# Performance work log

Measured on AMD Instinct MI355X. Metric: run time of the kernel, lower is better.

The kernel has to match this reference:

```python
import math
import jax, jax.numpy as jnp
from jax import lax

D_MODEL = 1024
BATCH = 8
SEQ = 2048
DEPTH = 1
DEC_BATCH = 16
DEC_SEQ = 32
PAST_LEN = 2048

CHUNK = 64
Q_BLOCK = 128
DA_HEADS = 8
DA_HD = 64
DA_V = 2 * DA_HD
LRU_W = D_MODEL
LRU_BLOCKS = 8
LRU_BW = LRU_W // LRU_BLOCKS
CONV_W = 4
LRU_C = 8.0
XA_HEADS = 4
XA_HD = 256
N_MEM = 256
N_BUCKETS = 32
MAX_DISTANCE = 128
D_FF = ((8 * D_MODEL + 3 * 256 - 1) // (3 * 256)) * 256
N_BRANCH = 3
EPS = 1e-6
DA_QK_W = DA_HEADS * 2 * DA_HD
DA_V_W = DA_HEADS * DA_V
XA_W = XA_HEADS * XA_HD
IN_SPLITS = (DA_QK_W, 2 * DA_QK_W, 2 * DA_QK_W + DA_V_W, 2 * DA_QK_W + DA_V_W + LRU_W, 2 * DA_QK_W + DA_V_W + 2 * LRU_W)
IN_W = 2 * DA_QK_W + DA_V_W + 2 * LRU_W + XA_W


def rms_norm(x, g):
    x32 = x.astype(jnp.float32)
    y = x32 * lax.rsqrt(jnp.mean(x32 * x32, axis=-1, keepdims=True) + EPS)
    return (y * g.astype(jnp.float32)).astype(x.dtype)


def rel_bucket(rel):
    half = N_BUCKETS // 2
    max_exact = half // 2
    n = jnp.abs(rel)
    nf = jnp.maximum(n, 1).astype(jnp.float32)
    large = max_exact + (jnp.log(nf / max_exact) / math.log(MAX_DISTANCE / max_exact) * (half - max_exact)).astype(jnp.int32)
    large = jnp.minimum(large, half - 1)
    return jnp.where(rel > 0, half, 0) + jnp.where(n < max_exact, n, large)


def rel_bias(q_pos, k_pos, rel_table):
    b = rel_bucket(k_pos[None, :] - q_pos[:, None])
    return jnp.moveaxis(rel_table[b], -1, 0).astype(jnp.float32)


def diff_attention(q, k, v, q_pos, k_pos, rel_table, lam, subln_g, lambda_init):
    logits = jnp.einsum("bqhcd,bkhcd->bhcqk", q, k).astype(jnp.float32) * (DA_HD ** -0.5)
    logits = logits + rel_bias(q_pos, k_pos, rel_table)[None, :, None]
    visible = (k_pos[None, :] // CHUNK) <= (q_pos[:, None] // CHUNK)
    logits = jnp.where(visible, logits, -1e30)
    p = jax.nn.softmax(logits, axis=-1)
    w = p[:, :, 0] - lam * p[:, :, 1]
    out = jnp.einsum("bhqk,bkhe->bqhe", w.astype(v.dtype), v)
    return rms_norm(out, subln_g) * (1.0 - lambda_init)


def blocked_queries(attend, q, q_pos):
    B, S = q.shape[:2]
    nb = S // Q_BLOCK
    qb = jnp.moveaxis(q.reshape((B, nb, Q_BLOCK) + q.shape[2:]), 1, 0)
    pb = q_pos.reshape(nb, Q_BLOCK)
    out = lax.map(lambda a: attend(a[0], a[1]), (qb, pb))
    return jnp.moveaxis(out, 0, 1).reshape((B, S) + out.shape[3:])


def lru_combine(left, right):
    a_l, b_l = left
    a_r, b_r = right
    return a_l * a_r, a_r * b_l + b_r


def rglru_branch(xb, gb, conv_state, h0, conv_w, conv_b, w_rg_a, b_rg_a, w_rg_x, b_rg_x, rg_lambda):
    B, S, _ = xb.shape
    xpad = jnp.concatenate([conv_state.astype(xb.dtype), xb], axis=1)
    xc = conv_b + sum(xpad[:, j:j + S] * conv_w[j] for j in range(CONV_W))
    new_conv = xpad[:, -(CONV_W - 1):]
    xh = xc.reshape(B, S, LRU_BLOCKS, LRU_BW)
    r = jax.nn.sigmoid((jnp.einsum("bsni,nij->bsnj", xh, w_rg_a).reshape(B, S, LRU_W) + b_rg_a).astype(jnp.float32))
    i = jax.nn.sigmoid((jnp.einsum("bsni,nij->bsnj", xh, w_rg_x).reshape(B, S, LRU_W) + b_rg_x).astype(jnp.float32))
    log_a = -LRU_C * r * jax.nn.softplus(-rg_lambda.astype(jnp.float32))
    a = jnp.exp(log_a)
    mult = jnp.sqrt(-jnp.expm1(2.0 * log_a))
    u = mult * (i * xc.astype(jnp.float32))
    u = u.at[:, 0].add(a[:, 0] * h0.astype(jnp.float32))
    _, h = lax.associative_scan(lru_combine, (a, u), axis=1)
    out = h.astype(xb.dtype) * jax.nn.gelu(gb)
    return out, new_conv, h[:, -1]


def memory_kv(mem, g, w_mem_kv):
    B, M, _ = mem.shape
    kv = (rms_norm(mem, g) @ w_mem_kv).reshape(B, M, 2, XA_HEADS, XA_HD)
    return kv[:, :, 0], kv[:, :, 1]


def cross_attention(q, mem_k, mem_v):
    logits = jnp.einsum("bqhd,bmhd->bhqm", q, mem_k).astype(jnp.float32) * (XA_HD ** -0.5)
    p = jax.nn.softmax(logits, axis=-1)
    return jnp.einsum("bhqm,bmhd->bqhd", p.astype(mem_v.dtype), mem_v)


def layer_forward(x, pos, past_k, past_v, past_pos, conv_state, h0, mem_k, mem_v, rel_table, lp, lambda_init):
    B, S, _ = x.shape
    h = rms_norm(x, lp["norm_mix"])
    q, k, v, xb, gb, qc = jnp.split(h @ lp["w_in"], IN_SPLITS, axis=-1)
    q = q.reshape(B, S, DA_HEADS, 2, DA_HD)
    k = k.reshape(B, S, DA_HEADS, 2, DA_HD)
    v = v.reshape(B, S, DA_HEADS, DA_V)
    if past_k is None:
        k_all, v_all, k_pos = k, v, pos
    else:
        k_all = jnp.concatenate([past_k.astype(k.dtype), k], axis=1)
        v_all = jnp.concatenate([past_v.astype(v.dtype), v], axis=1)
        k_pos = jnp.concatenate([past_pos, pos])
    lam = (jnp.exp(jnp.sum(lp["lambda_q1"] * lp["lambda_k1"]).astype(jnp.float32))
           - jnp.exp(jnp.sum(lp["lambda_q2"] * lp["lambda_k2"]).astype(jnp.float32)) + lambda_init)

    def attend(qq, pp):
        return diff_attention(qq, k_all, v_all, pp, k_pos, rel_table, lam, lp["subln_g"], lambda_init)

    if S > Q_BLOCK:
        a_out = blocked_queries(attend, q, pos)
    else:
        a_out = attend(q, pos)
    if conv_state is None:
        conv_state = jnp.zeros((B, CONV_W - 1, LRU_W), xb.dtype)
        h0 = jnp.zeros((B, LRU_W), jnp.float32)
    b_out, new_conv, h_last = rglru_branch(xb, gb, conv_state, h0, lp["conv_w"], lp["conv_b"], lp["w_rg_a"],
                                           lp["b_rg_a"], lp["w_rg_x"], lp["b_rg_x"], lp["rg_lambda"])
    c_out = cross_attention(qc.reshape(B, S, XA_HEADS, XA_HD), mem_k.astype(x.dtype), mem_v.astype(x.dtype))
    ya = a_out.reshape(B, S, DA_V_W) @ lp["w_proj_a"]
    yb = b_out @ lp["w_proj_b"]
    yc = c_out.reshape(B, S, XA_W) @ lp["w_proj_c"]
    gates = jax.nn.sigmoid((h @ lp["w_gate"] + lp["b_gate"]).astype(jnp.float32)).astype(x.dtype)
    gates = gates.reshape(B, S, N_BRANCH, D_MODEL)
    merged = gates[:, :, 0] * ya + gates[:, :, 1] * yb + gates[:, :, 2] * yc
    x = x + merged @ lp["w_out"]
    h2 = rms_norm(x, lp["norm_ffn"])
    g_ff, u_ff = jnp.split(h2 @ lp["w_ffn_in"], 2, axis=-1)
    x = x + (jax.nn.silu(g_ff) * u_ff) @ lp["w_ffn_out"]
    return x, k, v, new_conv, h_last


def setup_inputs(seed: int = 0) -> dict:
    key = jax.random.key(seed)
    ks = jax.random.split(key, 40)
    f32 = jnp.float32
    nrm = lambda i, shape, s: jax.random.normal(ks[i], shape, f32) * s
    gain = lambda i, shape: 1.0 + 0.05 * jax.random.normal(ks[i], shape, f32)
    u = jax.random.uniform(ks[39], (DEPTH, LRU_W), f32, 0.9, 0.999)
    s = u ** (1.0 / LRU_C)
    return {
        "x_prompt": nrm(0, (BATCH, SEQ, D_MODEL), 1.0),
        "x_sample": nrm(1, (DEC_BATCH, DEC_SEQ, D_MODEL), 1.0),
        "mem_prompt": nrm(2, (BATCH, N_MEM, D_MODEL), 1.0),
        "cache_k": nrm(3, (DEPTH, DEC_BATCH, PAST_LEN, DA_HEADS, 2, DA_HD), 1.0),
        "cache_v": nrm(4, (DEPTH, DEC_BATCH, PAST_LEN, DA_HEADS, DA_V), 1.0),
        "state_conv": nrm(5, (DEPTH, DEC_BATCH, CONV_W - 1, LRU_W), 1.0),
        "state_lru": nrm(6, (DEPTH, DEC_BATCH, LRU_W), 0.5),
        "cache_mem_k": nrm(7, (DEPTH, DEC_BATCH, N_MEM, XA_HEADS, XA_HD), 1.0),
        "cache_mem_v": nrm(8, (DEPTH, DEC_BATCH, N_MEM, XA_HEADS, XA_HD), 1.0),
        "rel_table": nrm(9, (N_BUCKETS, DA_HEADS), 0.5),
        "norm_mix": gain(10, (DEPTH, D_MODEL)),
        "w_in": nrm(11, (DEPTH, D_MODEL, IN_W), D_MODEL ** -0.5),
        "lambda_q1": nrm(12, (DEPTH, DA_HD), 0.1),
        "lambda_k1": nrm(13, (DEPTH, DA_HD), 0.1),
        "lambda_q2": nrm(14, (DEPTH, DA_HD), 0.1),
        "lambda_k2": nrm(15, (DEPTH, DA_HD), 0.1),
        "subln_g": gain(16, (DEPTH, DA_V)),
        "conv_w": nrm(17, (DEPTH, CONV_W, LRU_W), CONV_W ** -0.5),
        "conv_b": nrm(18, (DEPTH, LRU_W), 0.01),
        "w_rg_a": nrm(19, (DEPTH, LRU_BLOCKS, LRU_BW, LRU_BW), LRU_BW ** -0.5),
        "b_rg_a": nrm(20, (DEPTH, LRU_W), 0.01),
        "w_rg_x": nrm(21, (DEPTH, LRU_BLOCKS, LRU_BW, LRU_BW), LRU_BW ** -0.5),
        "b_rg_x": nrm(22, (DEPTH, LRU_W), 0.01),
        "rg_lambda": jnp.log(s / (1.0 - s)),
        "norm_mem": gain(23, (DEPTH, D_MODEL)),
        "w_mem_kv": nrm(24, (DEPTH, D_MODEL, 2 * XA_W), D_MODEL ** -0.5),
        "w_proj_a": nrm(25, (DEPTH, DA_V_W, D_MODEL), DA_V_W ** -0.5),
        "w_proj_b": nrm(26, (DEPTH, LRU_W, D_MODEL), LRU_W ** -0.5),
        "w_proj_c": nrm(27, (DEPTH, XA_W, D_MODEL), XA_W ** -0.5),
        "w_gate": nrm(28, (DEPTH, D_MODEL, N_BRANCH * D_MODEL), D_MODEL ** -0.5),
        "b_gate": nrm(29, (DEPTH, N_BRANCH * D_MODEL), 0.01),
        "w_out": nrm(30, (DEPTH, D_MODEL, D_MODEL), D_MODEL ** -0.5),
        "norm_ffn": gain(31, (DEPTH, D_MODEL)),
        "w_ffn_in": nrm(32, (DEPTH, D_MODEL, 2 * D_FF), D_MODEL ** -0.5),
        "w_ffn_out": nrm(33, (DEPTH, D_FF, D_MODEL), D_FF ** -0.5),
        "norm_final": gain(34, (D_MODEL,)),
    }


def reference(x_prompt, x_sample, mem_prompt, cache_k, cache_v, state_conv, state_lru, cache_mem_k, cache_mem_v,
              rel_table, norm_mix, w_in, lambda_q1, lambda_k1, lambda_q2, lambda_k2, subln_g, conv_w, conv_b,
              w_rg_a, b_rg_a, w_rg_x, b_rg_x, rg_lambda, norm_mem, w_mem_kv, w_proj_a, w_proj_b, w_proj_c,
              w_gate, b_gate, w_out, norm_ffn, w_ffn_in, w_ffn_out, norm_final):
    past_len = cache_k.shape[2]
    pos_p = jnp.arange(x_prompt.shape[1], dtype=jnp.int32)
    past_pos = jnp.arange(past_len, dtype=jnp.int32)
    pos_s = past_len + jnp.arange(x_sample.shape[1], dtype=jnp.int32)
    xp, xs = x_prompt, x_sample
    kp_l, vp_l, cp_l, hp_l, mkp_l, mvp_l = [], [], [], [], [], []
    ks_l, vs_l, cs_l, hs_l = [], [], [], []
    for l in range(DEPTH):
        lambda_init = 0.8 - 0.6 * math.exp(-0.3 * l)
        lp = dict(norm_mix=norm_mix[l], w_in=w_in[l], lambda_q1=lambda_q1[l], lambda_k1=lambda_k1[l],
                  lambda_q2=lambda_q2[l], lambda_k2=lambda_k2[l], subln_g=subln_g[l], conv_w=conv_w[l],
                  conv_b=conv_b[l], w_rg_a=w_rg_a[l], b_rg_a=b_rg_a[l], w_rg_x=w_rg_x[l], b_rg_x=b_rg_x[l],
                  rg_lambda=rg_lambda[l], w_proj_a=w_proj_a[l], w_proj_b=w_proj_b[l], w_proj_c=w_proj_c[l],
                  w_gate=w_gate[l], b_gate=b_gate[l], w_out=w_out[l], norm_ffn=norm_ffn[l],
                  w_ffn_in=w_ffn_in[l], w_ffn_out=w_ffn_out[l])
        mk, mv = memory_kv(mem_prompt, norm_mem[l], w_mem_kv[l])
# ... rest of the reference not shown
```

## Files before the change

kernel.hip:

```cpp
#include <hip/hip_runtime.h>
#include <cstdio>
#include <cstdint>

#ifndef MK_N_LAUNCHES
#define MK_N_LAUNCHES 1
#endif

#define LAS __attribute__((address_space(3)))
#define GAS __attribute__((address_space(1)))
typedef unsigned short bf16_t;
typedef short bf16x8 __attribute__((ext_vector_type(8)));
typedef short s16x4 __attribute__((ext_vector_type(4)));
typedef float f32x2 __attribute__((ext_vector_type(2)));
typedef float f32x4 __attribute__((ext_vector_type(4)));
typedef float f32x16 __attribute__((ext_vector_type(16)));
typedef unsigned u32x2 __attribute__((ext_vector_type(2)));
typedef unsigned u32x4 __attribute__((ext_vector_type(4)));
typedef __bf16 bf16x2_t __attribute__((ext_vector_type(2)));

constexpr int DM = 1024, TP = 16384, TS = 512, TT = TP + TS, TMEM = 2048, TALL = TT + TMEM;
constexpr int SEQ = 2048, NBATCH = 8, DSEQ = 32, DBATCH = 16, PAST = 2048;
constexpr int INW = 6144, GATEW = 3072, DFF = 2816;
constexpr float EPS = 1e-6f;
constexpr float LOG2E = 1.4426950408889634f;
// ... 193 lines not shown
            if (og + 1u == (tg + 1u) * nx) xb_add(&bar[XB_TOPGEN], 1u);
            else XB_SPIN(xb_ld(&bar[XB_TOPGEN]) == tg, bar);
            __builtin_amdgcn_fence(__ATOMIC_ACQUIRE, "agent");
            xb_add(&bar[XB_XGEN(b.x)], 1u);
            asm volatile("s_waitcnt vmcnt(0)" ::: "memory");
        } else {
            XB_SPIN(xb_ld(&bar[XB_XGEN(b.x)]) == gen, bar);
            __builtin_amdgcn_fence(__ATOMIC_ACQUIRE, "agent");
            asm volatile("s_waitcnt vmcnt(0)" ::: "memory");
        }
    }
    __syncthreads();
}

struct Args { const float* in[36]; float* out; unsigned char* ws; int ph_lo, ph_hi, li, pad; };
enum { I_XP = 0, I_XS, I_MEM, I_CK, I_CV, I_SCONV, I_SLRU, I_CMK, I_CMV, I_REL, I_NMIX, I_WIN, I_LQ1, I_LK1, I_LQ2, I_LK2, I_SUBG, I_CONVW, I_CONVB,
       I_WRGA, I_BRGA, I_WRGX, I_BRGX, I_RGL, I_NMEM, I_WMEM, I_WPA, I_WPB, I_WPC, I_WGATE, I_BGATE, I_WOUT, I_NFFN, I_WFI, I_WFO, I_NFIN };

__device__ __forceinline__ void transpose_item(const float* W, int K, int N, bf16_t* WT, int kb, int nb, int dst_row0, const float* kscale, LAS float* scr, int lane) {
    const int k0 = 64 * kb, n0 = 32 * nb;
#pragma unroll 8
    for (int i = 0; i < 32; ++i) { const int kk = 2 * i + (lane >> 5); scr[kk * 33 + (lane & 31)] = W[(size_t)(k0 + kk) * N + n0 + (lane & 31)]; }
    asm volatile("s_waitcnt lgkmcnt(0)" ::: "memory");
    const int c = lane & 7;
    float sc[8];
#pragma unroll
    for (int e = 0; e < 8; ++e) sc[e] = kscale ? kscale[k0 + 8 * c + e] : 1.0f;
#pragma unroll
    for (int j = 0; j < 4; ++j) { const int n = (lane >> 3) + 8 * j; const LAS float* s = scr + (8 * c) * 33 + n;
        u32x4 o; o.x = pk_bf16(s[0 * 33] * sc[0], s[1 * 33] * sc[1]); o.y = pk_bf16(s[2 * 33] * sc[2], s[3 * 33] * sc[3]);
        o.z = pk_bf16(s[4 * 33] * sc[4], s[5 * 33] * sc[5]); o.w = pk_bf16(s[6 * 33] * sc[6], s[7 * 33] * sc[7]);
        *(u32x4*)(WT + (size_t)(dst_row0 + n) * K + k0 + 8 * c) = o; }
    asm volatile("s_waitcnt lgkmcnt(0)" ::: "memory");
}
__device__ __forceinline__ void norm_row_bf16(const float* xrow, const float* gain, bf16_t* orow, int lane) {
    const f32x4* xr = (const f32x4*)xrow + lane; const f32x4* gr = (const f32x4*)gain + lane;
    f32x4 v[4]; float s = 0.f;
#pragma unroll
    for (int j = 0; j < 4; ++j) { v[j] = xr[64 * j]; s += (v[j].x * v[j].x + v[j].y * v[j].y) + (v[j].z * v[j].z + v[j].w * v[j].w); }
    const float rstd = 1.0f / sqrtf(wave_sum(s) * (1.0f / 1024.0f) + EPS);
    u32x2* o8 = (u32x2*)orow + lane;
#pragma unroll
    for (int j = 0; j < 4; ++j) { const f32x4 g = gr[64 * j]; u32x2 w; w.x = pk_bf16(v[j].x * rstd * g.x, v[j].y * rstd * g.y); w.y = pk_bf16(v[j].z * rstd * g.z, v[j].w * rstd * g.w); o8[64 * j] = w; }
}
__device__ __forceinline__ void p0_prologue(const Args& a, LAS unsigned char* lds, int gw, int NGW, int wave, int lane) {
    LAS float* scr = (LAS float*)(lds + wave * 16384);
    unsigned char* ws = a.ws;
    constexpr int I0 = 16 * 192, I1 = 16 * 96, I2 = 16 * 64, I3 = 16 * 32, I7 = 16 * 176, I8 = 44 * 32, I9 = 64;
    constexpr int NITEMS = I0 + I1 + I2 + 4 * I3 + I7 + I8 + 2 * I9;
    for (int it = gw; it < NITEMS; it += NGW) {
        int r = it;
        if (r < I0) { transpose_item(a.in[I_WIN], 1024, INW, (bf16_t*)(ws + WS_WCAT), r / 192, r % 192, 32 * (r % 192), nullptr, scr, lane); continue; } r -= I0;
        if (r < I1) { transpose_item(a.in[I_WGATE], 1024, GATEW, (bf16_t*)(ws + WS_WCAT), r / 96, r % 96, 6144 + 32 * (r % 96), nullptr, scr, lane); continue; } r -= I1;
        if (r < I2) { transpose_item(a.in[I_WMEM], 1024, 2048, (bf16_t*)(ws + WS_WCAT), r / 64, r % 64, 9216 + 32 * (r % 64), nullptr, scr, lane); continue; } r -= I2;
        if (r < I3) { transpose_item(a.in[I_WPA], 1024, 1024, (bf16_t*)(ws + WS_WP), r / 32, r % 32, 32 * (r % 32), nullptr, scr, lane); continue; } r -= I3;
        if (r < I3) { transpose_item(a.in[I_WPB], 1024, 1024, (bf16_t*)(ws + WS_WP), r / 32, r % 32, 1024 + 32 * (r % 32), nullptr, scr, lane); continue; } r -= I3;
        if (r < I3) { transpose_item(a.in[I_WPC], 1024, 1024, (bf16_t*)(ws + WS_WP), r / 32, r % 32, 2048 + 32 * (r % 32), nullptr, scr, lane); continue; } r -= I3;
        if (r < I3) { transpose_item(a.in[I_WOUT], 1024, 1024, (bf16_t*)(ws + WS_WO), r / 32, r % 32, 32 * (r % 32), nullptr, scr, lane); continue; } r -= I3;
        if (r < I7) { const int nb = r % 176, n0 = 32 * nb; const int ch0 = n0 < DFF ? n0 : n0 - DFF; const int dst = 256 * (ch0 / 128) + (n0 < DFF ? 0 : 128) + (ch0 % 128);
            transpose_item(a.in[I_WFI], 1024, 2 * DFF, (bf16_t*)(ws + WS_WFI), r / 176, nb, dst, a.in[I_NFFN], scr, lane); continue; } r -= I7;
// ... 204 lines not shown
    }
}
struct Fin3 { bf16_t* MG;
    __device__ __forceinline__ void operator()(int row, int col, f32x4 v, int) const { u32x2 w; w.x = pk_bf16(v[0], v[1]); w.y = pk_bf16(v[2], v[3]); *(u32x2*)(MG + (size_t)row * DM + col) = w; } };
struct Fin4 { const float* xs; float* X1; bf16_t* X1B; float* SS;
    __device__ __forceinline__ void operator()(int row, int col, f32x4 v, int ct) const {
        const f32x4 a = v + *(const f32x4*)(xs + (size_t)(row - TP) * DM + col);
        *(f32x4*)(X1 + (size_t)row * DM + col) = a; u32x2 w; w.x = pk_bf16(a[0], a[1]); w.y = pk_bf16(a[2], a[3]); *(u32x2*)(X1B + (size_t)row * DM + col) = w;
        float ss = (a[0] * a[0] + a[1] * a[1]) + (a[2] * a[2] + a[3] * a[3]);
        ss += __shfl_xor(ss, 1); ss += __shfl_xor(ss, 2); ss += __shfl_xor(ss, 4); ss += __shfl_xor(ss, 8);
        if ((threadIdx.x & 15) == 0) SS[(size_t)row * 16 + ct] = ss; } };
struct Fin6 { float* X1;
    __device__ __forceinline__ void operator()(int row, int col, f32x4 v, int) const { float* p = X1 + (size_t)row * DM + col; *(f32x4*)p = v + *(const f32x4*)p; } };

struct P2Ctx {
    const Args* a; LAS unsigned char* lds; int tid, lane, wid;
    const bf16_t *Q, *Kb, *Vb, *XB, *GG, *QC, *MK, *MV, *WRG; bf16_t *AO, *BO, *CO;
};
template <int NB>
__device__ __forceinline__ float softmax_step(f32x16 (&s)[NB], float& m, float& l) {
    float mx = s[0][0];
#pragma unroll
    for (int b = 0; b < NB; ++b)
#pragma unroll
        for (int r = 0; r < 16; ++r) mx = fmaxf(mx, s[b][r]);
    mx = fmaxf(mx, __shfl_xor(mx, 32));
    const float mn = fmaxf(m, mx), alpha = fexp2(m - mn);
    float ps = 0.f;
#pragma unroll
    for (int b = 0; b < NB; ++b)
#pragma unroll
        for (int r = 0; r < 16; ++r) { const float p = fexp2(s[b][r] - mn); s[b][r] = p; ps += p; }
    l = l * alpha + ps; m = mn;
    return alpha;
}
__device__ __forceinline__ bf16x8 pack_p(const f32x16& s, int h) {
    u32x4 w; w.x = pk_bf16(s[8 * h + 0], s[8 * h + 1]); w.y = pk_bf16(s[8 * h + 2], s[8 * h + 3]); w.z = pk_bf16(s[8 * h + 4], s[8 * h + 5]); w.w = pk_bf16(s[8 * h + 6], s[8 * h + 7]);
    return __builtin_bit_cast(bf16x8, w);
}
__device__ __forceinline__ bf16x8 v_frag(const LAS unsigned char* vimg, int ncb, int s, int cb, int lane) {
    const int hi = lane >> 5, g16 = (lane >> 4) & 1, i = lane & 15;
    const LAS unsigned char* p = vimg + ((2 * s) * ncb + cb) * 512 + (4 * hi + (i >> 2)) * 64 + g16 * 32 + (i & 3) * 8;
    const s16x4 lo = vtr(p), hv = vtr(p + ncb * 512);
    return (bf16x8){lo[0], lo[1], lo[2], lo[3], hv[0], hv[1], hv[2], hv[3]};
}
__device__ __forceinline__ void subln_store(f32x16 (&o)[4], const float* subg, bf16_t* dst  , int lane) {
    const int hi = lane >> 5;
    float ss = 0.f;
#pragma unroll
    for (int cb = 0; cb < 4; ++cb)
#pragma unroll
        for (int r = 0; r < 16; ++r) ss += o[cb][r] * o[cb][r];
    ss += __shfl_xor(ss, 32);
    const float rstd = (1.0f - LAMBDA_INIT) / sqrtf(ss * (1.0f / 128.0f) + EPS);
#pragma unroll
    for (int cb = 0; cb < 4; ++cb)
#pragma unroll
        for (int g = 0; g < 4; ++g) { const int dv0 = 32 * cb + 8 * g + 4 * hi; const f32x4 sg = *(const f32x4*)(subg + dv0);
            u32x2 w; w.x = pk_bf16(o[cb][4 * g + 0] * rstd * sg[0], o[cb][4 * g + 1] * rstd * sg[1]); w.y = pk_bf16(o[cb][4 * g + 2] * rstd * sg[2], o[cb][4 * g + 3] * rstd * sg[3]);
            *(u32x2*)(dst + dv0) = w; }
}

__device__ __forceinline__ void attnA_unit(const P2Ctx& C, int b, int h, int qb) {
    LAS unsigned char* lds = C.lds; const int tid = C.tid, lane = C.lane, wid = C.wid;
    const int comp = wid >> 2, qs = wid & 3, r32 = lane & 31, hi = lane >> 5;
    const int q0 = qb * 128, trow0 = b * SEQ;
    const int qpos = q0 + qs * 32 + r32; const size_t qrow = (size_t)(trow0 + qpos);
    const int qcw = (q0 + qs * 32) >> 6, ntw = qcw + 1, NT = 2 * qb + 2;
    const LAS float* lut = (const LAS float*)(lds + LUT_OFF) + h * 256;
    const float lam = *(const LAS float*)(lds + LAM_OFF);
    bf16x8 qf[4];
#pragma unroll
    for (int ds = 0; ds < 4; ++ds) qf[ds] = *(const bf16x8*)(C.Q + qrow * DM + h * 128 + comp * 64 + ds * 16 + hi * 8);
    u32x4 kreg[2], vreg[2];
    const int kkey = tid >> 3, kch = tid & 7;
#define A_ISSUE(kt) do { const size_t tr_ = (size_t)(trow0 + (kt) * 64); \
        kreg[0] = *(const u32x4*)(C.Kb + (tr_ + kkey) * DM + h * 128 + kch * 8); kreg[1] = *(const u32x4*)(C.Kb + (tr_ + kkey) * DM + h * 128 + 64 + kch * 8); \
        _Pragma("unroll") for (int i_ = 0; i_ < 2; ++i_) { const int idx_ = tid + 512 * i_; vreg[i_] = *(const u32x4*)(C.Vb + (tr_ + (idx_ >> 4)) * DM + h * 128 + (idx_ & 15) * 8); } } while (0)
#define A_WRITE(st) do { LAS unsigned char* sb_ = lds + (st) * 32768; \
        *(LAS u32x4*)(sb_ + kkey * 128 + ((kch ^ ((kkey >> 1) & 7)) << 4)) = kreg[0]; *(LAS u32x4*)(sb_ + 8192 + kkey * 128 + ((kch ^ ((kkey >> 1) & 7)) << 4)) = kreg[1]; \
        _Pragma("unroll") for (int i_ = 0; i_ < 2; ++i_) { const int idx_ = tid + 512 * i_, key_ = idx_ >> 4, ch_ = idx_ & 15; \
            *(LAS u32x4*)(sb_ + 16384 + ((key_ >> 3) * 4 + (ch_ >> 2)) * 512 + (key_ & 7) * 64 + (ch_ & 3) * 16) = vreg[i_]; } } while (0)
    f32x16 o[4];
#pragma unroll
    for (int cb = 0; cb < 4; ++cb)
#pragma unroll
        for (int r = 0; r < 16; ++r) o[cb][r] = 0.f;
    float m = -1e30f, l = 0.f;
    A_ISSUE(0); A_WRITE(0); __syncthreads();
    for (int kt = 0; kt < NT; ++kt) {
        if (kt + 1 < NT) A_ISSUE(kt + 1);
        if (kt < ntw) {
            const LAS unsigned char* sb = lds + (kt & 1) * 32768;
            const int relmax = kt * 64 + 63 - (q0 + qs * 32);
            const bool far = (relmax + 192 <= 0);
            f32x16 s[2];
            { const float c0 = far ? lut[0] : 0.f;
#pragma unroll
              for (int kb = 0; kb < 2; ++kb)
#pragma unroll
                  for (int r = 0; r < 16; ++r) s[kb][r] = c0; }
#pragma unroll
            for (int ds = 0; ds < 4; ++ds)
#pragma unroll
                for (int kb = 0; kb < 2; ++kb) { const int key = kb * 32 + r32, ch = 2 * ds + hi;
                    const bf16x8 kf = *(const LAS bf16x8*)(sb + comp * 8192 + key * 128 + ((ch ^ ((key >> 1) & 7)) << 4));
                    s[kb] = MFMA32(kf, qf[ds], s[kb]); }
            if (!far) {
#pragma unroll
                for (int kb = 0; kb < 2; ++kb)
#pragma unroll
                    for (int r = 0; r < 16; ++r) { const int rel = kt * 64 + kb * 32 + crow(r, hi) - qpos; const int idx = rel + 192 > 0 ? rel + 192 : 0; s[kb][r] += lut[idx]; }
            }
            const float alpha = softmax_step<2>(s, m, l);
#pragma unroll
            for (int cb = 0; cb < 4; ++cb)
#pragma unroll
                for (int r = 0; r < 16; ++r) o[cb][r] *= alpha;
            bf16x8 pf[4];
            pf[0] = pack_p(s[0], 0); pf[1] = pack_p(s[0], 1); pf[2] = pack_p(s[1], 0); pf[3] = pack_p(s[1], 1);
#pragma unroll
            for (int cb = 0; cb < 4; ++cb)
#pragma unroll
                for (int ks = 0; ks < 4; ++ks) o[cb] = MFMA32(v_frag(sb + 16384, 4, ks, cb, lane), pf[ks], o[cb]);
        }
        if (kt + 1 < NT) A_WRITE((kt + 1) & 1);
        __syncthreads();
    }
#undef A_ISSUE
#undef A_WRITE
    l += __shfl_xor(l, 32);
    const float inv = 1.0f / l;
    LAS float* X2 = (LAS float*)(lds + 65536);
    if (comp == 1) {
#pragma unroll
        for (int cb = 0; cb < 4; ++cb)
#pragma unroll
            for (int r = 0; r < 16; ++r) X2[((qs * 4 + cb) * 16 + r) * 64 + lane] = o[cb][r] * inv;
    }
    __syncthreads();
    if (comp == 0) {
#pragma unroll
        for (int cb = 0; cb < 4; ++cb)
#pragma unroll
            for (int r = 0; r < 16; ++r) o[cb][r] = o[cb][r] * inv - lam * X2[((qs * 4 + cb) * 16 + r) * 64 + lane];
// ... 181 lines not shown
        l += __shfl_xor(l, 32);
        const float inv = 1.0f / l;
        bf16_t* dst = C.CO + (trow0 + qs * 32 + r32) * DM + h * 256 + dvh * 128;
#pragma unroll
        for (int cb = 0; cb < 4; ++cb)
#pragma unroll
            for (int g = 0; g < 4; ++g) { const int dv0 = 32 * cb + 8 * g + 4 * hi;
                u32x2 w; w.x = pk_bf16(o[cb][4 * g + 0] * inv, o[cb][4 * g + 1] * inv); w.y = pk_bf16(o[cb][4 * g + 2] * inv, o[cb][4 * g + 3] * inv);
                *(u32x2*)(dst + dv0) = w; }
    }
    __syncthreads();
}

__device__ __forceinline__ void lru_unit(const P2Ctx& C, int sg, int n) {
    LAS unsigned char* lds = C.lds; const int tid = C.tid, lane = C.lane, wid = C.wid;
    const Args& a = *C.a;
    const bool smp = sg >= 8; const int b = smp ? sg - 8 : sg; const int S = smp ? DSEQ : SEQ; const size_t t0 = smp ? (size_t)(TP + b * DSEQ) : (size_t)(b * SEQ);
    LAS unsigned char* XC = lds;
    LAS float* AA = (LAS float*)(lds + 16384);
    LAS float* UU = (LAS float*)(lds + 49152);
    LAS float* SEG = (LAS float*)(lds + 81920);
    LAS float* CAR = (LAS float*)(lds + 86016);
    const int r32 = lane & 31, hi = lane >> 5, chb = wid & 3, tkb = wid >> 2;
    const int chl = chb * 32 + r32, chg = n * 128 + chl;
    const float ba = a.in[I_BRGA][chg], bx = a.in[I_BRGX][chg];
    const float sp8 = 8.0f * log1pf(expf(-a.in[I_RGL][chg]));
    const int cg = tid & 15;
    if (tid < 128) CAR[tid] = smp ? a.in[I_SLRU][b * 1024 + n * 128 + tid] : 0.f;
    const int nchunks = (S + 63) / 64;
    for (int ck = 0; ck < nchunks; ++ck) {
#pragma unroll
// ... 48 lines not shown
#pragma unroll
          for (int t = 0; t < 16; ++t) { const int tok = seg * 16 + t, tt = ck * 64 + tok; const float av = AA[tok * 128 + c], uv = UU[tok * 128 + c]; hv = av * hv + uv;
              if (tt < S) { const size_t off = (t0 + tt) * DM + n * 128 + c; const float gg = bf2f(C.GG[off]);
                  C.BO[off] = (bf16_t)(pk_bf16(hv * gg, 0.f) & 0xffffu); } }
          __syncthreads();
          if (seg == 3) CAR[c] = hv; }
    }
    __syncthreads();
    if (tid < 128) a.out[(smp ? O_HS : O_HP) + (size_t)b * 1024 + n * 128 + tid] = CAR[tid];
    __syncthreads();
}


__device__ __forceinline__ void lru_unit_p(const P2Ctx& C, int b, int n, int chq) {
    LAS unsigned char* lds = C.lds; const int tid = C.tid, lane = C.lane, wid = C.wid;
    const Args& a = *C.a;
    const size_t t0 = (size_t)(b * SEQ);
    LAS unsigned char* XC = lds;
    LAS float* AA = (LAS float*)(lds + 65536);
    LAS float* UU = (LAS float*)(lds + 98304);
    LAS float* SEG = (LAS float*)(lds + EXTRA_OFF + 9216);
    LAS float* CAR = (LAS float*)(lds + EXTRA_OFF + 13312);
    const int r32 = lane & 31, hi = lane >> 5;
    const int chl = chq * 32 + r32, chg = n * 128 + chl;
    const bf16_t* wpa = C.WRG + ((size_t)n * 128 + chl) * 128 + hi * 8; const bf16_t* wpx = wpa + (size_t)8 * 128 * 128;
    const float ba = a.in[I_BRGA][chg], bx = a.in[I_BRGX][chg];
    const float sp8 = 8.0f * log1pf(expf(-a.in[I_RGL][chg]));
    const int cg = tid & 15, run = tid >> 4;
    if (tid < 32) CAR[tid] = 0.f;
    for (int ck = 0; ck < 8; ++ck) {
        { float cw[4][8], cb8[8];
// ... 56 lines not shown
          for (int s = 0; s < seg; ++s) hin = SEG[(s * 32 + c) * 2] * hin + SEG[(s * 32 + c) * 2 + 1];
          float hv = hin;
#pragma unroll
          for (int t = 0; t < 16; ++t) { const int tok = seg * 16 + t; const float av = AA[tok * 32 + c], uv = UU[tok * 32 + c]; hv = av * hv + uv;
              C.BO[off0 + (size_t)t * DM] = (bf16_t)(pk_bf16(hv * bf2f(gg[t]), 0.f) & 0xffffu); }
          __syncthreads();
          if (seg == 15) CAR[c] = hv; }
    }
    __syncthreads();
    if (tid < 32) a.out[O_HP + (size_t)b * 1024 + n * 128 + chq * 32 + tid] = CAR[tid];
    __syncthreads();
}

constexpr int P2_N_LRU_P = 256, P2_N_B = 128, P2_N_A = 1024, P2_N_CP = 512, P2_N_CS = 64, P2_N_LRU_S = 128;
constexpr int P2_NITEMS = P2_N_LRU_P + P2_N_B + P2_N_A + P2_N_CP + P2_N_CS + P2_N_LRU_S;
__device__ __forceinline__ void p2_mixers(const Args& a, LAS unsigned char* lds, int tid, int lane, int wid, int rep) {
    unsigned char* ws0 = a.ws;
    { LAS float* lut = (LAS float*)(lds + LUT_OFF);
      for (int e = tid; e < 8 * 256; e += 512) { const int h = e >> 8, rel = (e & 255) - 192; const int nn = rel < 0 ? -rel : rel;
          int bk = nn < 8 ? nn : (nn >= 91 ? 15 : nn >= 64 ? 14 : nn >= 46 ? 13 : nn >= 32 ? 12 : nn >= 23 ? 11 : nn >= 16 ? 10 : nn >= 12 ? 9 : 8);
          if (rel > 0) bk += 16;
          lut[e] = a.in[I_REL][bk * 8 + h] * LOG2E; }
      if (tid < 64) { float d1 = a.in[I_LQ1][tid] * a.in[I_LK1][tid], d2 = a.in[I_LQ2][tid] * a.in[I_LK2][tid]; d1 = wave_sum(d1); d2 = wave_sum(d2);
          if (tid == 0) *(LAS float*)(lds + LAM_OFF) = expf(d1) - expf(d2) + LAMBDA_INIT; } }
    __syncthreads();
    unsigned* queue = (unsigned*)(ws0 + WS_CTL) + CW_QUEUE + 64 * rep;
    volatile LAS unsigned* slot = (volatile LAS unsigned*)(lds + MISC_OFF + 64);
    for (;;) {
        if (tid == 0) *slot = __hip_atomic_fetch_add(queue, 1u, __ATOMIC_RELAXED, __HIP_MEMORY_SCOPE_AGENT);
        __syncthreads();
        int it = (int)*slot;
        __syncthreads();
        if (it >= P2_NITEMS) break;
        int tid_ = tid; asm volatile("" : "+v"(tid_));
        unsigned char* ws = ws0; asm volatile("" : "+s"(ws));
        P2Ctx C; C.a = &a; C.lds = lds; C.tid = tid_; C.lane = tid_ & 63; C.wid = __builtin_amdgcn_readfirstlane(tid_ >> 6);
        C.Q = (const bf16_t*)(ws + WS_Q); C.Kb = (const bf16_t*)(ws + WS_K); C.Vb = (const bf16_t*)(ws + WS_V); C.XB = (const bf16_t*)(ws + WS_XB); C.GG = (const bf16_t*)(ws + WS_GG);
        C.QC = (const bf16_t*)(ws + WS_QC); C.MK = (const bf16_t*)(ws + WS_MK); C.MV = (const bf16_t*)(ws + WS_MV); C.WRG = (const bf16_t*)(ws + WS_WRG);
        C.AO = (bf16_t*)(ws + WS_AO); C.BO = (bf16_t*)(ws + WS_BO); C.CO = (bf16_t*)(ws + WS_CO);
#ifndef UNIT_MASK
#define UNIT_MASK 0xFF
#endif
#ifndef DUPU
#define DUPU 0
#endif
        if (it < P2_N_LRU_P) { if (UNIT_MASK & 1) lru_unit_p(C, it >> 5, (it >> 2) & 7, it & 3); if (DUPU & 1) lru_unit_p(C, it >> 5, (it >> 2) & 7, it & 3); continue; } it -= P2_N_LRU_P;
        if (it < P2_N_B) { if (UNIT_MASK & 2) attnB_unit(C, it >> 3, it & 7); if (DUPU & 2) attnB_unit(C, it >> 3, it & 7); continue; } it -= P2_N_B;
        if (it < P2_N_A) { const int qb = 15 - (it >> 6), bh = it & 63; if (UNIT_MASK & 4) attnA_unit(C, bh >> 3, bh & 7, qb); if (DUPU & 4) attnA_unit(C, bh >> 3, bh & 7, qb); continue; } it -= P2_N_A;
        if (it < P2_N_CP) { const int qblk = it & 15, bh = it >> 4; if (UNIT_MASK & 8) attnC_unit<false>(C, bh >> 2, bh & 3, qblk); if (DUPU & 8) attnC_unit<false>(C, bh >> 2, bh & 3, qblk); continue; } it -= P2_N_CP;
        if (it < P2_N_CS) { if (UNIT_MASK & 16) attnC_unit<true>(C, it >> 2, it & 3, 0); continue; } it -= P2_N_CS;
        if (UNIT_MASK & 1) lru_unit(C, 8 + (it >> 3), it & 7);
    }
}

__device__ __forceinline__ void p7_final(const Args& a, int gw, int NGW, int lane) {
    const float* X2 = (const float*)(a.ws + WS_X1);
    const f32x4* gr = (const f32x4*)a.in[I_NFIN] + lane;
    for (int mrow = gw; mrow < TT; mrow += NGW) {
        const f32x4* xr = (const f32x4*)(X2 + (size_t)mrow * DM) + lane;
        f32x4 v[4]; float s = 0.f;
#pragma unroll
        for (int j = 0; j < 4; ++j) { v[j] = xr[64 * j]; s += (v[j].x * v[j].x + v[j].y * v[j].y) + (v[j].z * v[j].z + v[j].w * v[j].w); }
        const float rstd = 1.0f / sqrtf(wave_sum(s) * (1.0f / 1024.0f) + EPS);
        f32x4* o = (f32x4*)(a.out + (mrow < TP ? O_YP + (size_t)mrow * DM : O_YS + (size_t)(mrow - TP) * DM)) + lane;
#pragma unroll
        for (int j = 0; j < 4; ++j) { const f32x4 g = gr[64 * j]; o[64 * j] = v[j] * rstd * g; }
    }
}

constexpr int N_PHASES = 8;
__global__ void __launch_bounds__(NWAVES * 64, 2) fwd_kernel(Args args) {
    __shared__ __attribute__((aligned(16))) unsigned char lds_raw[LDS_BYTES];
    LAS unsigned char* lds = (LAS unsigned char*)lds_raw;
    const int tid = threadIdx.x, lane = tid & 63, wave = __builtin_amdgcn_readfirstlane(tid >> 6);
    const int G = gridDim.x, bx = blockIdx.x;
    const int vcu = (G % 8 == 0) ? (bx % 8) * (G / 8) + bx / 8 : bx;
    const int gw = vcu * NWAVES + wave, NGW = G * NWAVES;
    unsigned char* ws = args.ws;
    unsigned* ctl = (unsigned*)(ws + WS_CTL);
    for (int u = tid; u < (LDS_BYTES - EXTRA_OFF) / 4; u += NWAVES * 64) ((LAS unsigned*)(lds + EXTRA_OFF))[u] = 0u;
    __syncthreads();
    XcdBarrier bar; bar.bar = ctl + CW_BAR; bar.x = 0; bar.st = nullptr;
    if (MK_N_LAUNCHES == 1) bar = xcd_barrier_post(ctl + CW_BAR, (volatile LAS unsigned*)(lds + MISC_OFF + 32));
    const int lo = args.ph_lo, hi = args.ph_hi;
#ifndef PH_MASK
#define PH_MASK 0xFF
#endif
#define IN(k) (((PH_MASK >> (k)) & 1) && lo <= (k) && (k) < hi)
#define SEAM(k) do { if (IN(k) && IN((k) + 1)) xcd_barrier(bar); } while (0)

#ifndef DUP_MASK
#define DUP_MASK 0
#endif
#define PHASE(k, ...) do { if (IN(k)) { { const int rep_ = 0; (void)rep_; __VA_ARGS__ } if ((DUP_MASK >> (k)) & 1) { xcd_barrier(bar); { const int rep_ = 1; (void)rep_; __VA_ARGS__ } } } SEAM(k); } while (0)

    PHASE(0, p0_prologue(args, lds, gw, NGW, wave, lane); );
    PHASE(1,
        Sched1 S{(const char*)(ws + WS_XN), (const char*)(ws + WS_WCAT), G, bx};
        Epi1 E{(bf16_t*)(ws + WS_Q), (bf16_t*)(ws + WS_K), (bf16_t*)(ws + WS_V), (bf16_t*)(ws + WS_XB), (bf16_t*)(ws + WS_GG), (bf16_t*)(ws + WS_QC), (bf16_t*)(ws + WS_G),
               (bf16_t*)(ws + WS_MK), (bf16_t*)(ws + WS_MV), args.out, args.in[I_BGATE]};
        pg8::gemm_phase(lds, 1024, S, E); );
    PHASE(2, p2_mixers(args, lds, tid, lane, wave, rep_); );
    PHASE(3,
        Sched2 S{(const char*)(ws + WS_AO), (const char*)(ws + WS_BO), (const char*)(ws + WS_CO), (const char*)(ws + WS_WP), G, bx};
        Epi2 E{(const bf16_t*)(ws + WS_G), (bf16_t*)(ws + WS_MG)};
        pg8::gemm_phase(lds, 1024, S, E);
        Fin3 F{(bf16_t*)(ws + WS_MG)};
        tail_gemm<3>(lds, (const bf16_t*)(ws + WS_AO), (const bf16_t*)(ws + WS_BO), (const bf16_t*)(ws + WS_CO), (const bf16_t*)(ws + WS_WP), 1024, (const bf16_t*)(ws + WS_G), F, G, bx); );
    PHASE(4,
// ... 42 lines not shown
```

Measured before the change: 1.362 ms.

## Pipeline attention-A K/V loads via direct global-to-LDS DMA with lazy softmax rescale

Attention-A units now copy K/V tiles straight from global memory into a 4-stage LDS ring with global_load_lds, prefetching two tiles ahead. This replaces register staging and the per-tile __syncthreads with vmcnt waits plus barriers. The softmax only rescales the running max when a tile's scores exceed a threshold (lazy rescale), and one wave group defers its P·V matmul by one tile so it overlaps the other group's QK work. Kernel arguments are also re-read through the kernarg segment pointer to ease scalar register pressure. The risks are numerical drift from the lazy max, higher LDS use, and a schedule that depends on fragile waitcnt counts.

```diff
diff --git a/kernel.hip b/kernel.hip
--- a/kernel.hip
+++ b/kernel.hip
@@ -231,6 +231,8 @@
 }
 
 struct Args { const float* in[36]; float* out; unsigned char* ws; int ph_lo, ph_hi, li, pad; };
+typedef const __attribute__((address_space(4))) Args CArgs;
+#define KARGS() ({ CArgs* p_ = (CArgs*)__builtin_amdgcn_kernarg_segment_ptr(); asm volatile("" : "+s"(p_)); p_; })
 enum { I_XP = 0, I_XS, I_MEM, I_CK, I_CV, I_SCONV, I_SLRU, I_CMK, I_CMV, I_REL, I_NMIX, I_WIN, I_LQ1, I_LK1, I_LQ2, I_LK2, I_SUBG, I_CONVW, I_CONVB,
        I_WRGA, I_BRGA, I_WRGX, I_BRGX, I_RGL, I_NMEM, I_WMEM, I_WPA, I_WPB, I_WPC, I_WGATE, I_BGATE, I_WOUT, I_NFFN, I_WFI, I_WFO, I_NFIN };
 
@@ -260,7 +262,7 @@
 #pragma unroll
     for (int j = 0; j < 4; ++j) { const f32x4 g = gr[64 * j]; u32x2 w; w.x = pk_bf16(v[j].x * rstd * g.x, v[j].y * rstd * g.y); w.y = pk_bf16(v[j].z * rstd * g.z, v[j].w * rstd * g.w); o8[64 * j] = w; }
 }
-__device__ __forceinline__ void p0_prologue(const Args& a, LAS unsigned char* lds, int gw, int NGW, int wave, int lane) {
+__device__ __forceinline__ void p0_prologue(CArgs& a, LAS unsigned char* lds, int gw, int NGW, int wave, int lane) {
     LAS float* scr = (LAS float*)(lds + wave * 16384);
     unsigned char* ws = a.ws;
     constexpr int I0 = 16 * 192, I1 = 16 * 96, I2 = 16 * 64, I3 = 16 * 32, I7 = 16 * 176, I8 = 44 * 32, I9 = 64;
@@ -495,7 +497,7 @@
     __device__ __forceinline__ void operator()(int row, int col, f32x4 v, int) const { float* p = X1 + (size_t)row * DM + col; *(f32x4*)p = v + *(const f32x4*)p; } };
 
 struct P2Ctx {
-    const Args* a; LAS unsigned char* lds; int tid, lane, wid;
+    CArgs* a; LAS unsigned char* lds; int tid, lane, wid;
     const bf16_t *Q, *Kb, *Vb, *XB, *GG, *QC, *MK, *MV, *WRG; bf16_t *AO, *BO, *CO;
 };
 template <int NB>
@@ -525,6 +527,20 @@
     const s16x4 lo = vtr(p), hv = vtr(p + ncb * 512);
     return (bf16x8){lo[0], lo[1], lo[2], lo[3], hv[0], hv[1], hv[2], hv[3]};
 }
+template <int NCB>
+__device__ __forceinline__ void v_frags_asm(const LAS unsigned char* vimg, int cb, int lane, bf16x8 (&vf)[4]) {
+    const int hi = lane >> 5, g16 = (lane >> 4) & 1, i = lane & 15;
+    const unsigned a = (unsigned)(unsigned long long)(vimg + cb * 512 + (4 * hi + (i >> 2)) * 64 + g16 * 32 + (i & 3) * 8);
+    s16x4 lo[4], hv[4];
+#define VTR_(dst, off) asm volatile("ds_read_b64_tr_b16 %0, %1 offset:%2" : "=&v"(dst) : "v"(a), "i"(off) : "memory")
+    VTR_(lo[0], 0 * NCB * 512); VTR_(hv[0], 1 * NCB * 512); VTR_(lo[1], 2 * NCB * 512); VTR_(hv[1], 3 * NCB * 512);
+    VTR_(lo[2], 4 * NCB * 512); VTR_(hv[2], 5 * NCB * 512); VTR_(lo[3], 6 * NCB * 512); VTR_(hv[3], 7 * NCB * 512);
+#undef VTR_
+    asm volatile("s_waitcnt lgkmcnt(0)" : "+v"(lo[0]), "+v"(hv[0]), "+v"(lo[1]), "+v"(hv[1]), "+v"(lo[2]), "+v"(hv[2]), "+v"(lo[3]), "+v"(hv[3]) :: "memory");
+    __builtin_amdgcn_sched_barrier(0);
+#pragma unroll
+    for (int ks = 0; ks < 4; ++ks) vf[ks] = (bf16x8){lo[ks][0], lo[ks][1], lo[ks][2], lo[ks][3], hv[ks][0], hv[ks][1], hv[ks][2], hv[ks][3]};
+}
 __device__ __forceinline__ void subln_store(f32x16 (&o)[4], const float* subg, bf16_t* dst  , int lane) {
     const int hi = lane >> 5;
     float ss = 0.f;
@@ -542,8 +558,9 @@
             *(u32x2*)(dst + dv0) = w; }
 }
 
+constexpr float ATHR = 8.0f;
 __device__ __forceinline__ void attnA_unit(const P2Ctx& C, int b, int h, int qb) {
-    LAS unsigned char* lds = C.lds; const int tid = C.tid, lane = C.lane, wid = C.wid;
+    LAS unsigned char* lds = C.lds; const int lane = C.lane, wid = C.wid;
     const int comp = wid >> 2, qs = wid & 3, r32 = lane & 31, hi = lane >> 5;
     const int q0 = qb * 128, trow0 = b * SEQ;
     const int qpos = q0 + qs * 32 + r32; const size_t qrow = (size_t)(trow0 + qpos);
@@ -553,63 +570,92 @@
     bf16x8 qf[4];
 #pragma unroll
     for (int ds = 0; ds < 4; ++ds) qf[ds] = *(const bf16x8*)(C.Q + qrow * DM + h * 128 + comp * 64 + ds * 16 + hi * 8);
-    u32x4 kreg[2], vreg[2];
-    const int kkey = tid >> 3, kch = tid & 7;
-#define A_ISSUE(kt) do { const size_t tr_ = (size_t)(trow0 + (kt) * 64); \
-        kreg[0] = *(const u32x4*)(C.Kb + (tr_ + kkey) * DM + h * 128 + kch * 8); kreg[1] = *(const u32x4*)(C.Kb + (tr_ + kkey) * DM + h * 128 + 64 + kch * 8); \
-        _Pragma("unroll") for (int i_ = 0; i_ < 2; ++i_) { const int idx_ = tid + 512 * i_; vreg[i_] = *(const u32x4*)(C.Vb + (tr_ + (idx_ >> 4)) * DM + h * 128 + (idx_ & 15) * 8); } } while (0)
-#define A_WRITE(st) do { LAS unsigned char* sb_ = lds + (st) * 32768; \
-        *(LAS u32x4*)(sb_ + kkey * 128 + ((kch ^ ((kkey >> 1) & 7)) << 4)) = kreg[0]; *(LAS u32x4*)(sb_ + 8192 + kkey * 128 + ((kch ^ ((kkey >> 1) & 7)) << 4)) = kreg[1]; \
-        _Pragma("unroll") for (int i_ = 0; i_ < 2; ++i_) { const int idx_ = tid + 512 * i_, key_ = idx_ >> 4, ch_ = idx_ & 15; \
-            *(LAS u32x4*)(sb_ + 16384 + ((key_ >> 3) * 4 + (ch_ >> 2)) * 512 + (key_ & 7) * 64 + (ch_ & 3) * 16) = vreg[i_]; } } while (0)
+    const int kkey = 8 * wid + (lane >> 3), kchs = (lane & 7) ^ ((kkey >> 1) & 7);
+    const bf16_t* ksrc = C.Kb + ((size_t)trow0 + kkey) * DM + h * 128 + kchs * 8;
+    const bf16_t* vsrc[2];
+#pragma unroll
+    for (int i = 0; i < 2; ++i) { const int p = 2 * wid + i, kg = p >> 1, cbv = 2 * (p & 1) + (lane >> 5), vkey = kg * 8 + ((lane >> 2) & 7), vch = cbv * 4 + (lane & 3);
+        vsrc[i] = C.Vb + ((size_t)trow0 + vkey) * DM + h * 128 + vch * 8; }
+#define A_DMA(kt) do { LAS unsigned char* sb_ = lds + ((kt) & 3) * 32768; const size_t go_ = (size_t)(kt) * 64 * DM; \
+        __builtin_amdgcn_global_load_lds((const unsigned*)(ksrc + go_), (LAS unsigned*)(sb_ + wid * 1024), 16, 0, 0); \
+        __builtin_amdgcn_global_load_lds((const unsigned*)(ksrc + go_ + 64), (LAS unsigned*)(sb_ + 8192 + wid * 1024), 16, 0, 0); \
+        __builtin_amdgcn_global_load_lds((const unsigned*)(vsrc[0] + go_), (LAS unsigned*)(sb_ + 16384 + (2 * wid) * 1024), 16, 0, 0); \
+        __builtin_amdgcn_global_load_lds((const unsigned*)(vsrc[1] + go_), (LAS unsigned*)(sb_ + 16384 + (2 * wid + 1) * 1024), 16, 0, 0); } while (0)
+#define A_WAITBAR(ahead) do { if ((ahead) >= 2) asm volatile("s_waitcnt vmcnt(8)" ::: "memory"); else if ((ahead) == 1) asm volatile("s_waitcnt vmcnt(4)" ::: "memory"); else asm volatile("s_waitcnt vmcnt(0)" ::: "memory"); \
+        __builtin_amdgcn_s_barrier(); asm volatile("" ::: "memory"); } while (0)
     f32x16 o[4];
 #pragma unroll
     for (int cb = 0; cb < 4; ++cb)
 #pragma unroll
         for (int r = 0; r < 16; ++r) o[cb][r] = 0.f;
-    float m = -1e30f, l = 0.f;
-    A_ISSUE(0); A_WRITE(0); __syncthreads();
+    float mhat = 0.f, l = 0.f;
+    bf16x8 pf[4];
+#pragma unroll
+    for (int i = 0; i < 4; ++i) pf[i] = (bf16x8){0, 0, 0, 0, 0, 0, 0, 0};
+#define A_PV(kt) do { const LAS unsigned char* vimg_ = lds + ((kt) & 3) * 32768 + 16384; \
+        _Pragma("unroll") for (int cb = 0; cb < 4; ++cb) { bf16x8 vf[4]; v_frags_asm<4>(vimg_, cb, lane, vf); \
+            _Pragma("unroll") for (int ks = 0; ks < 4; ++ks) o[cb] = MFMA32(vf[ks], pf[ks], o[cb]); } } while (0)
+    A_DMA(0); A_DMA(1);
+    A_WAITBAR(1);
     for (int kt = 0; kt < NT; ++kt) {
-        if (kt + 1 < NT) A_ISSUE(kt + 1);
+        if (kt + 2 < NT) A_DMA(kt + 2);
+        if (comp == 1 && kt >= 1 && kt - 1 < ntw) A_PV(kt - 1);
         if (kt < ntw) {
-            const LAS unsigned char* sb = lds + (kt & 1) * 32768;
+            const LAS unsigned char* sb = lds + (kt & 3) * 32768;
+            const LAS unsigned char* kb = sb + comp * 8192;
             const int relmax = kt * 64 + 63 - (q0 + qs * 32);
             const bool far = (relmax + 192 <= 0);
             f32x16 s[2];
-            { const float c0 = far ? lut[0] : 0.f;
-#pragma unroll
-              for (int kb = 0; kb < 2; ++kb)
-#pragma unroll
-                  for (int r = 0; r < 16; ++r) s[kb][r] = c0; }
+            { const float c0 = (far ? lut[0] : 0.f) - mhat;
+#pragma unroll
+              for (int kb2 = 0; kb2 < 2; ++kb2)
+#pragma unroll
+                  for (int r = 0; r < 16; ++r) s[kb2][r] = c0; }
 #pragma unroll
             for (int ds = 0; ds < 4; ++ds)
 #pragma unroll
-                for (int kb = 0; kb < 2; ++kb) { const int key = kb * 32 + r32, ch = 2 * ds + hi;
-                    const bf16x8 kf = *(const LAS bf16x8*)(sb + comp * 8192 + key * 128 + ((ch ^ ((key >> 1) & 7)) << 4));
-                    s[kb] = MFMA32(kf, qf[ds], s[kb]); }
+                for (int kb2 = 0; kb2 < 2; ++kb2) { const int key = kb2 * 32 + r32, ch = 2 * ds + hi;
+                    const bf16x8 kf = *(const LAS bf16x8*)(kb + key * 128 + ((ch ^ ((key >> 1) & 7)) << 4));
+                    s[kb2] = MFMA32(kf, qf[ds], s[kb2]); }
             if (!far) {
 #pragma unroll
-                for (int kb = 0; kb < 2; ++kb)
-#pragma unroll
-                    for (int r = 0; r < 16; ++r) { const int rel = kt * 64 + kb * 32 + crow(r, hi) - qpos; const int idx = rel + 192 > 0 ? rel + 192 : 0; s[kb][r] += lut[idx]; }
+                for (int kb2 = 0; kb2 < 2; ++kb2)
+#pragma unroll
+                    for (int r = 0; r < 16; ++r) { const int rel = kt * 64 + kb2 * 32 + crow(r, hi) - qpos; const int idx = rel + 192 > 0 ? rel + 192 : 0; s[kb2][r] += lut[idx]; }
             }
-            const float alpha = softmax_step<2>(s, m, l);
-#pragma unroll
-            for (int cb = 0; cb < 4; ++cb)
-#pragma unroll
-                for (int r = 0; r < 16; ++r) o[cb][r] *= alpha;
-            bf16x8 pf[4];
+            float mx = fmaxf(s[0][0], s[1][0]);
+#pragma unroll
+            for (int r = 1; r < 16; ++r) mx = fmaxf(fmaxf(mx, s[0][r]), s[1][r]);
+            mx = fmaxf(mx, __shfl_xor(mx, 32));
+            if (kt == 0 || __any(mx > ATHR)) {
+                const float dl = kt == 0 ? mx : fmaxf(mx, 0.f);
+                mhat += dl;
+                const float f = kt == 0 ? 1.0f : fexp2(-dl); l *= f;
+#pragma unroll
+                for (int kb2 = 0; kb2 < 2; ++kb2)
+#pragma unroll
+                    for (int r = 0; r < 16; ++r) s[kb2][r] -= dl;
+#pragma unroll
+                for (int cb = 0; cb < 4; ++cb)
+#pragma unroll
+                    for (int r = 0; r < 16; ++r) o[cb][r] *= f;
+            }
+            float ps = 0.f;
+#pragma unroll
+            for (int kb2 = 0; kb2 < 2; ++kb2)
+#pragma unroll
+                for (int r = 0; r < 16; ++r) { const float p = fexp2(s[kb2][r]); s[kb2][r] = p; ps += p; }
+            l += ps;
             pf[0] = pack_p(s[0], 0); pf[1] = pack_p(s[0], 1); pf[2] = pack_p(s[1], 0); pf[3] = pack_p(s[1], 1);
-#pragma unroll
-            for (int cb = 0; cb < 4; ++cb)
-#pragma unroll
-                for (int ks = 0; ks < 4; ++ks) o[cb] = MFMA32(v_frag(sb + 16384, 4, ks, cb, lane), pf[ks], o[cb]);
+            if (comp == 0) A_PV(kt);
         }
-        if (kt + 1 < NT) A_WRITE((kt + 1) & 1);
-        __syncthreads();
-    }
-#undef A_ISSUE
-#undef A_WRITE
+        { const int lastt = NT - 1 < kt + 2 ? NT - 1 : kt + 2; const int ahead = lastt - (kt + 1); A_WAITBAR(ahead); }
+    }
+    if (comp == 1 && NT - 1 < ntw) A_PV(NT - 1);
+    __syncthreads();
+#undef A_DMA
+#undef A_WAITBAR
+#undef A_PV
     l += __shfl_xor(l, 32);
     const float inv = 1.0f / l;
     LAS float* X2 = (LAS float*)(lds + 65536);
@@ -821,7 +867,7 @@
 
 __device__ __forceinline__ void lru_unit(const P2Ctx& C, int sg, int n) {
     LAS unsigned char* lds = C.lds; const int tid = C.tid, lane = C.lane, wid = C.wid;
-    const Args& a = *C.a;
+    CArgs& a = *C.a;
     const bool smp = sg >= 8; const int b = smp ? sg - 8 : sg; const int S = smp ? DSEQ : SEQ; const size_t t0 = smp ? (size_t)(TP + b * DSEQ) : (size_t)(b * SEQ);
     LAS unsigned char* XC = lds;
     LAS float* AA = (LAS float*)(lds + 16384);
@@ -900,7 +946,7 @@
 
 __device__ __forceinline__ void lru_unit_p(const P2Ctx& C, int b, int n, int chq) {
     LAS unsigned char* lds = C.lds; const int tid = C.tid, lane = C.lane, wid = C.wid;
-    const Args& a = *C.a;
+    CArgs& a = *C.a;
     const size_t t0 = (size_t)(b * SEQ);
     LAS unsigned char* XC = lds;
     LAS float* AA = (LAS float*)(lds + 65536);
@@ -987,7 +1033,8 @@
 
 constexpr int P2_N_LRU_P = 256, P2_N_B = 128, P2_N_A = 1024, P2_N_CP = 512, P2_N_CS = 64, P2_N_LRU_S = 128;
 constexpr int P2_NITEMS = P2_N_LRU_P + P2_N_B + P2_N_A + P2_N_CP + P2_N_CS + P2_N_LRU_S;
-__device__ __forceinline__ void p2_mixers(const Args& a, LAS unsigned char* lds, int tid, int lane, int wid, int rep) {
+__device__ __forceinline__ void p2_mixers(CArgs& a0, LAS unsigned char* lds, int tid, int lane, int wid, int rep) {
+    CArgs& a = a0;
     unsigned char* ws0 = a.ws;
     { LAS float* lut = (LAS float*)(lds + LUT_OFF);
       for (int e = tid; e < 8 * 256; e += 512) { const int h = e >> 8, rel = (e & 255) - 192; const int nn = rel < 0 ? -rel : rel;
@@ -1006,8 +1053,7 @@
         __syncthreads();
         if (it >= P2_NITEMS) break;
         int tid_ = tid; asm volatile("" : "+v"(tid_));
-        unsigned char* ws = ws0; asm volatile("" : "+s"(ws));
-        P2Ctx C; C.a = &a; C.lds = lds; C.tid = tid_; C.lane = tid_ & 63; C.wid = __builtin_amdgcn_readfirstlane(tid_ >> 6);
+        P2Ctx C; C.a = KARGS(); unsigned char* ws = C.a->ws; C.lds = lds; C.tid = tid_; C.lane = tid_ & 63; C.wid = __builtin_amdgcn_readfirstlane(tid_ >> 6);
         C.Q = (const bf16_t*)(ws + WS_Q); C.Kb = (const bf16_t*)(ws + WS_K); C.Vb = (const bf16_t*)(ws + WS_V); C.XB = (const bf16_t*)(ws + WS_XB); C.GG = (const bf16_t*)(ws + WS_GG);
         C.QC = (const bf16_t*)(ws + WS_QC); C.MK = (const bf16_t*)(ws + WS_MK); C.MV = (const bf16_t*)(ws + WS_MV); C.WRG = (const bf16_t*)(ws + WS_WRG);
         C.AO = (bf16_t*)(ws + WS_AO); C.BO = (bf16_t*)(ws + WS_BO); C.CO = (bf16_t*)(ws + WS_CO);
@@ -1017,16 +1063,16 @@
 #ifndef DUPU
 #define DUPU 0
 #endif
-        if (it < P2_N_LRU_P) { if (UNIT_MASK & 1) lru_unit_p(C, it >> 5, (it >> 2) & 7, it & 3); if (DUPU & 1) lru_unit_p(C, it >> 5, (it >> 2) & 7, it & 3); continue; } it -= P2_N_LRU_P;
-        if (it < P2_N_B) { if (UNIT_MASK & 2) attnB_unit(C, it >> 3, it & 7); if (DUPU & 2) attnB_unit(C, it >> 3, it & 7); continue; } it -= P2_N_B;
-        if (it < P2_N_A) { const int qb = 15 - (it >> 6), bh = it & 63; if (UNIT_MASK & 4) attnA_unit(C, bh >> 3, bh & 7, qb); if (DUPU & 4) attnA_unit(C, bh >> 3, bh & 7, qb); continue; } it -= P2_N_A;
-        if (it < P2_N_CP) { const int qblk = it & 15, bh = it >> 4; if (UNIT_MASK & 8) attnC_unit<false>(C, bh >> 2, bh & 3, qblk); if (DUPU & 8) attnC_unit<false>(C, bh >> 2, bh & 3, qblk); continue; } it -= P2_N_CP;
+        if (it < P2_N_LRU_P) { if (UNIT_MASK & 1) for (int rp = 0; rp < ((DUPU & 1) ? 2 : 1); ++rp) lru_unit_p(C, it >> 5, (it >> 2) & 7, it & 3); continue; } it -= P2_N_LRU_P;
+        if (it < P2_N_B) { if (UNIT_MASK & 2) for (int rp = 0; rp < ((DUPU & 2) ? 2 : 1); ++rp) attnB_unit(C, it >> 3, it & 7); continue; } it -= P2_N_B;
+        if (it < P2_N_A) { const int qb = 15 - (it >> 6), bh = it & 63; if (UNIT_MASK & 4) for (int rp = 0; rp < ((DUPU & 4) ? 2 : 1); ++rp) attnA_unit(C, bh >> 3, bh & 7, qb); continue; } it -= P2_N_A;
+        if (it < P2_N_CP) { const int qblk = it & 15, bh = it >> 4; if (UNIT_MASK & 8) for (int rp = 0; rp < ((DUPU & 8) ? 2 : 1); ++rp) attnC_unit<false>(C, bh >> 2, bh & 3, qblk); continue; } it -= P2_N_CP;
         if (it < P2_N_CS) { if (UNIT_MASK & 16) attnC_unit<true>(C, it >> 2, it & 3, 0); continue; } it -= P2_N_CS;
         if (UNIT_MASK & 1) lru_unit(C, 8 + (it >> 3), it & 7);
     }
 }
 
-__device__ __forceinline__ void p7_final(const Args& a, int gw, int NGW, int lane) {
+__device__ __forceinline__ void p7_final(CArgs& a, int gw, int NGW, int lane) {
     const float* X2 = (const float*)(a.ws + WS_X1);
     const f32x4* gr = (const f32x4*)a.in[I_NFIN] + lane;
     for (int mrow = gw; mrow < TT; mrow += NGW) {
@@ -1049,13 +1095,13 @@
     const int G = gridDim.x, bx = blockIdx.x;
     const int vcu = (G % 8 == 0) ? (bx % 8) * (G / 8) + bx / 8 : bx;
     const int gw = vcu * NWAVES + wave, NGW = G * NWAVES;
-    unsigned char* ws = args.ws;
-    unsigned* ctl = (unsigned*)(ws + WS_CTL);
+    unsigned char* ws0 = KARGS()->ws;
+    unsigned* ctl = (unsigned*)(ws0 + WS_CTL);
     for (int u = tid; u < (LDS_BYTES - EXTRA_OFF) / 4; u += NWAVES * 64) ((LAS unsigned*)(lds + EXTRA_OFF))[u] = 0u;
     __syncthreads();
     XcdBarrier bar; bar.bar = ctl + CW_BAR; bar.x = 0; bar.st = nullptr;
     if (MK_N_LAUNCHES == 1) bar = xcd_barrier_post(ctl + CW_BAR, (volatile LAS unsigned*)(lds + MISC_OFF + 32));
-    const int lo = args.ph_lo, hi = args.ph_hi;
+    const int lo = KARGS()->ph_lo, hi = KARGS()->ph_hi;
 #ifndef PH_MASK
 #define PH_MASK 0xFF
 #endif
@@ -1065,7 +1111,7 @@
 #ifndef DUP_MASK
 #define DUP_MASK 0
 #endif
-#define PHASE(k, ...) do { if (IN(k)) { { const int rep_ = 0; (void)rep_; __VA_ARGS__ } if ((DUP_MASK >> (k)) & 1) { xcd_barrier(bar); { const int rep_ = 1; (void)rep_; __VA_ARGS__ } } } SEAM(k); } while (0)
+#define PHASE(k, ...) do { if (IN(k)) { { const int rep_ = 0; (void)rep_; CArgs& args = *KARGS(); unsigned char* ws = args.ws; (void)ws; __VA_ARGS__ } if ((DUP_MASK >> (k)) & 1) { xcd_barrier(bar); { const int rep_ = 1; (void)rep_; CArgs& args = *KARGS(); unsigned char* ws = args.ws; (void)ws; __VA_ARGS__ } } } SEAM(k); } while (0)
 
     PHASE(0, p0_prologue(args, lds, gw, NGW, wave, lane); );
     PHASE(1,
```

After: 1.294 ms. 1.05x faster.
